# Kernel optimization log

Measured on AMD Instinct MI355X. Metric: run time of the kernel, lower is better.

## Reference

```python
"""Hybrid decoder layer with parallel head groups (Hymba-style integration).

Each layer has two sub-layers, each with sandwich RMSNorm and adaLN conditioning:
  1. Token mixing: one combined input projection whose columns are split between
     (A) multi-head latent attention (DeepSeek-V3 style MLA: low-rank q and kv
     latents, decoupled shared rotary key, causal softmax attention swept in
     128-query blocks) and (B) a gated short causal convolution mixer
     (y = B * conv3(C * h)). Head-group outputs are concatenated and passed
     through one output projection.
  2. Channel mixing: gated MLP with a causal depthwise width-3 convolution over
     positions between the up-projection and the SiLU gate.
Every sub-layer: h = RMSNorm_pre(x) * (1 + scale) + shift; out = f(h);
x = x + gate * RMSNorm_post(out), with (shift, scale, gate) from c.

Inputs:  x (BATCH, SEQ, D_MODEL) f32, c (BATCH, D_MODEL) f32,
         positions (BATCH, SEQ) int32, per-layer weights stacked on a DEPTH axis.
Output:  (BATCH, SEQ, D_MODEL).
"""
import math
import jax, jax.numpy as jnp
from jax import lax
import numpy as np

D_MODEL = 2048
BATCH = 2
SEQ = 8192
DEPTH = 1

MIX_WIDTH = D_MODEL
CONV_WIDTH = MIX_WIDTH // 2
MLA_HEADS = 8
QK_NOPE_DIM = 128
QK_ROPE_DIM = 64
V_HEAD_DIM = 128
Q_LORA_RANK = 768
KV_LORA_RANK = 512
ROPE_THETA = 10000.0
Q_BLOCK = 128
D_FF = 5632
CONV_K = 3
RMS_EPS = 1e-6
N_MOD = 6

IN_SPLITS = (Q_LORA_RANK, KV_LORA_RANK, QK_ROPE_DIM, CONV_WIDTH, CONV_WIDTH, CONV_WIDTH)
IN_COLS = sum(IN_SPLITS)


def rms_norm(x, g):
    xf = x.astype(jnp.float32)
    y = xf * lax.rsqrt(jnp.mean(xf * xf, axis=-1, keepdims=True) + RMS_EPS)
    return (y * g.astype(jnp.float32)).astype(x.dtype)


def rope(x, cos, sin):
    x1, x2 = jnp.split(x, 2, axis=-1)
    return jnp.concatenate([x1 * cos - x2 * sin, x2 * cos + x1 * sin], axis=-1)


def causal_dwconv3(u, w, b):
    s = u.shape[1]
    up = jnp.pad(u, ((0, 0), (CONV_K - 1, 0), (0, 0)))
    return up[:, :s] * w[0] + up[:, 1:s + 1] * w[1] + u * w[2] + b


def mla_attention(q_nope, q_rope, k_nope, k_rope, v):
    b, s, h, _ = q_nope.shape
    nb = s // Q_BLOCK
    scale = 1.0 / math.sqrt(QK_NOPE_DIM + QK_ROPE_DIM)
    k_idx = jnp.arange(s)
    neg = jnp.finfo(jnp.float32).min

    def blockify(t):
        return t.reshape(b, nb, Q_BLOCK, *t.shape[2:]).swapaxes(0, 1)

    def one_block(args):
        qn, qr, i = args
        sc = (jnp.einsum('bqhd,bkhd->bhqk', qn, k_nope)
              + jnp.einsum('bqhd,bkd->bhqk', qr, k_rope)).astype(jnp.float32) * scale
        q_idx = i * Q_BLOCK + jnp.arange(Q_BLOCK)
        mask = k_idx[None, :] <= q_idx[:, None]
        sc = jnp.where(mask, sc, neg)
        p = jax.nn.softmax(sc, axis=-1).astype(v.dtype)
        return jnp.einsum('bhqk,bkhd->bqhd', p, v)

    out = lax.map(one_block, (blockify(q_nope), blockify(q_rope), jnp.arange(nb)))
    return out.swapaxes(0, 1).reshape(b, s, h * V_HEAD_DIM)


def setup_inputs(seed: int = 0) -> dict:
    key = jax.random.key(seed)
    ks = jax.random.split(key, 24)
    f32 = jnp.float32

    def nrm(k, shape, fan_in):
        return jax.random.normal(k, shape, f32) * (fan_in ** -0.5)

    def gain(k, n):
        return 1.0 + 0.02 * jax.random.normal(k, (DEPTH, n), f32)

    x = jax.random.normal(ks[0], (BATCH, SEQ, D_MODEL), f32)
    c = jax.random.normal(ks[1], (BATCH, D_MODEL), f32)
    offset = jax.random.randint(ks[2], (BATCH, 1), 0, 1024, dtype=jnp.int32)
    positions = offset + jnp.arange(SEQ, dtype=jnp.int32)[None, :]
    return {
        "x": x,
        "c": c,
        "positions": positions,
        "w_ada": nrm(ks[3], (DEPTH, D_MODEL, N_MOD * D_MODEL), D_MODEL),
        "b_ada": 0.02 * jax.random.normal(ks[4], (DEPTH, N_MOD * D_MODEL), f32),
        "g_pre_mix": gain(ks[5], D_MODEL),
        "g_post_mix": gain(ks[6], D_MODEL),
        "w_in": nrm(ks[7], (DEPTH, D_MODEL, IN_COLS), D_MODEL),
        "g_q": gain(ks[8], Q_LORA_RANK),
        "w_uq": nrm(ks[9], (DEPTH, Q_LORA_RANK, MLA_HEADS * (QK_NOPE_DIM + QK_ROPE_DIM)), Q_LORA_RANK),
        "g_kv": gain(ks[10], KV_LORA_RANK),
        "w_ukv": nrm(ks[11], (DEPTH, KV_LORA_RANK, MLA_HEADS * (QK_NOPE_DIM + V_HEAD_DIM)), KV_LORA_RANK),
        "conv_w_mix": nrm(ks[12], (DEPTH, CONV_K, CONV_WIDTH), CONV_K),
        "conv_b_mix": 0.02 * jax.random.normal(ks[13], (DEPTH, CONV_WIDTH), f32),
        "w_o": nrm(ks[14], (DEPTH, MIX_WIDTH, D_MODEL), MIX_WIDTH),
        "g_pre_ffn": gain(ks[15], D_MODEL),
        "g_post_ffn": gain(ks[16], D_MODEL),
        "w_up": nrm(ks[17], (DEPTH, D_MODEL, 2 * D_FF), D_MODEL),
        "conv_w_ffn": nrm(ks[18], (DEPTH, CONV_K, 2 * D_FF), CONV_K),
        "conv_b_ffn": 0.02 * jax.random.normal(ks[19], (DEPTH, 2 * D_FF), f32),
        "w_down": nrm(ks[20], (DEPTH, D_FF, D_MODEL), D_FF),
    }


def reference(x, c, positions, w_ada, b_ada, g_pre_mix, g_post_mix, w_in, g_q, w_uq,
              g_kv, w_ukv, conv_w_mix, conv_b_mix, w_o, g_pre_ffn, g_post_ffn,
              w_up, conv_w_ffn, conv_b_ffn, w_down):
    b, s, _ = x.shape
    inv_freq = 1.0 / (ROPE_THETA ** (jnp.arange(0, QK_ROPE_DIM, 2, dtype=jnp.float32) / QK_ROPE_DIM))
    ang = positions.astype(jnp.float32)[..., None] * inv_freq
    cos = jnp.cos(ang).astype(x.dtype)
    sin = jnp.sin(ang).astype(x.dtype)
    c_act = jax.nn.silu(c)
    cut = np.cumsum(IN_SPLITS)[:-1].tolist()

    for l in range(DEPTH):
        mod = c_act @ w_ada[l] + b_ada[l]
        sh_m, sc_m, gt_m, sh_f, sc_f, gt_f = [m[:, None, :] for m in jnp.split(mod, N_MOD, axis=-1)]

        h = rms_norm(x, g_pre_mix[l]) * (1.0 + sc_m) + sh_m
        proj = h @ w_in[l]
        q_lat, kv_lat, k_rope, gate_b, gate_c, conv_in = jnp.split(proj, cut, axis=-1)

        q = (rms_norm(q_lat, g_q[l]) @ w_uq[l]).reshape(b, s, MLA_HEADS, QK_NOPE_DIM + QK_ROPE_DIM)
        q_nope, q_rope = q[..., :QK_NOPE_DIM], q[..., QK_NOPE_DIM:]
        q_rope = rope(q_rope, cos[:, :, None, :], sin[:, :, None, :])
        k_rope = rope(k_rope, cos, sin)
        kv = (rms_norm(kv_lat, g_kv[l]) @ w_ukv[l]).reshape(b, s, MLA_HEADS, QK_NOPE_DIM + V_HEAD_DIM)
        k_nope, v = kv[..., :QK_NOPE_DIM], kv[..., QK_NOPE_DIM:]
        attn_out = mla_attention(q_nope, q_rope, k_nope, k_rope, v)

        conv_out = gate_b * causal_dwconv3(gate_c * conv_in, conv_w_mix[l], conv_b_mix[l])

        mix = jnp.concatenate([attn_out, conv_out], axis=-1) @ w_o[l]
        x = x + gt_m * rms_norm(mix, g_post_mix[l])

        h = rms_norm(x, g_pre_ffn[l]) * (1.0 + sc_f) + sh_f
        u = causal_dwconv3(h @ w_up[l], conv_w_ffn[l], conv_b_ffn[l])
        a, g = jnp.split(u, 2, axis=-1)
        y = (jax.nn.silu(g) * a) @ w_down[l]
        x = x + gt_f * rms_norm(y, g_post_ffn[l])
    return x
```

## Files before the change

kernel.hip:

```cpp
#include <hip/hip_runtime.h>
#include <hip/hip_cooperative_groups.h>
#include <cstdio>
#include <cstdint>
namespace cg = cooperative_groups;

constexpr int BATCH = 2, SEQ = 8192, DM = 2048, M = BATCH * SEQ;
constexpr int QL = 768, KVL = 512, ROPE = 64, CW = 1024, INC = 4416, INP = 4608;
constexpr int NH = 8, DQK = 192, NQ = NH * DQK  , NKV = NH * 256  ;
constexpr int DFF = 5632, NUP = 2 * DFF;
constexpr int NMODC = 6 * DM;
constexpr float RMS_EPS = 1e-6f;
constexpr int PC_Q = 0, PC_KV = 768, PC_GB = 1280, PC_GC = 2304, PC_CI = 3328, PC_KR = 4352;
constexpr int UP_TA = 20, UP_TB = 24;

constexpr size_t MiB = 1u << 20;
constexpr size_t WS_WUP = 0, WS_WDN = 44 * MiB, WS_MOD = 66 * MiB;
constexpr size_t WS_XN = 68 * MiB;
constexpr size_t WS_WIN = 132 * MiB, WS_WUQ = 150 * MiB, WS_WUKV = 153 * MiB, WS_WO = 155 * MiB, WS_CS = 163 * MiB;
constexpr size_t WS_PROJ = 168 * MiB;
constexpr size_t WS_QN = 312 * MiB, WS_KVN = 336 * MiB, WS_KR = 352 * MiB, WS_Q = 354 * MiB, WS_KV = 402 * MiB;
constexpr size_t WS_U = 132 * MiB;
constexpr size_t WS_ACT = 324 * MiB;
constexpr size_t WS_Y = 132 * MiB;
constexpr size_t WS_END = 500 * MiB;
// ... 203 lines not shown
#undef PG8_MMA
#undef PG8_WAIT_V
#undef PG8_WAIT_L
#undef PG8_BAR
#undef PG8_SCHED
}
}
namespace att {
constexpr int NW = 8, QBLK = 32, KVBLK = 64, QB = NW * QBLK, DV = 128;
constexpr int KROW = 400;
constexpr int SHM_K = KVBLK * KROW, SHM_V = KVBLK * DV * 2;
constexpr int OFF_V = 0, OFF_K = 2 * SHM_V, OFF_WS = OFF_K + 2 * SHM_K, LDS_BYTES = OFF_WS + NW * 64 * 4;
constexpr float SCALE = 0.07216878364870322f;
constexpr float THR = 8.f;
#define SBAR() __builtin_amdgcn_sched_barrier(0)
__device__ __forceinline__ int v_st(int k, int c) { const int kk = (k & ~0xC) | ((k & 4) << 1) | ((k & 8) >> 1); return ((kk >> 3) * 4 + (c >> 5)) * 512 + ((kk & 7) * 32 + (c & 31)) * 2; }
__device__ __forceinline__ int v_rd_base(int lane) { return ((lane & 3) << 3) | (((lane >> 2) & 3) << 6) | (((lane >> 4) & 1) << 5) | (((lane >> 5) & 1) << 8); }
constexpr int v_rd_off(int d0, int ks, int half) { return d0 * 512 + ks * 4096 + half * 2048; }
__device__ __forceinline__ int crow(int r, int hi) { return (r & 3) + 8 * (r >> 2) + 4 * hi; }
__device__ __forceinline__ unsigned cvtpk(float lo, float hi) { unsigned r; asm volatile("v_cvt_pk_bf16_f32 %0, %1, %2" : "=v"(r) : "v"(lo), "v"(hi)); return r; }
__device__ __forceinline__ void mask_tile(f32x16& p0, f32x16& p1, int dq) {
    const float NEG = -__builtin_inff();
#pragma unroll
    for (int r = 0; r < 16; ++r) { const int c = (r & 3) + 8 * (r >> 2);
        if (dq - c < 0) p0[r] = NEG;
        if (dq - c - 32 < 0) p1[r] = NEG; }
}
__device__ __forceinline__ void partialSM(f32x16& p0, f32x16& p1, float& m_reg, float& mn, float& alpha) {
    float pmax = p0[0];
#pragma unroll
    for (int r = 1; r < 16; ++r) pmax = fmaxf(pmax, p0[r]);
#pragma unroll
    for (int r = 0; r < 16; ++r) pmax = fmaxf(pmax, p1[r]);
    { auto rr = __builtin_amdgcn_permlane32_swap(__float_as_uint(pmax), __float_as_uint(pmax), false, false);
      pmax = fmaxf(__uint_as_float(rr[0]), __uint_as_float(rr[1])); }
    constexpr float C2 = 1.4426950408889634f * SCALE;
    if (__builtin_expect(__all((pmax - m_reg) * SCALE <= THR), 1)) { mn = m_reg; alpha = 1.f; }
    else { mn = fmaxf(m_reg, pmax); alpha = __builtin_amdgcn_exp2f((m_reg - mn) * C2); m_reg = mn; }
    const float mnL = -mn * C2;
#pragma unroll
    for (int r = 0; r < 16; ++r) p0[r] = fmaf(p0[r], C2, mnL);
#pragma unroll
    for (int r = 0; r < 16; ++r) p1[r] = fmaf(p1[r], C2, mnL);
#pragma unroll
    for (int r = 0; r < 16; ++r) p0[r] = __builtin_amdgcn_exp2f(p0[r]);
}
__device__ __forceinline__ void finishSM(f32x16& p0, f32x16& p1, float alpha, float& l_reg, bf16x8& pa0, bf16x8& pa1, bf16x8& pa2, bf16x8& pa3) {
#pragma unroll
    for (int r = 0; r < 16; ++r) p1[r] = __builtin_amdgcn_exp2f(p1[r]);
    float ps = 0;
#pragma unroll
    for (int r = 0; r < 16; ++r) ps += p0[r];
#pragma unroll
    for (int r = 0; r < 16; ++r) ps += p1[r];
    { auto rr = __builtin_amdgcn_permlane32_swap(__float_as_uint(ps), __float_as_uint(ps), false, false);
      ps = __uint_as_float(rr[0]) + __uint_as_float(rr[1]); }
    l_reg = l_reg * alpha + ps;
#define PK4(P, B_, OUT) do { unsigned a0 = cvtpk(P[B_+0], P[B_+1]), a1 = cvtpk(P[B_+2], P[B_+3]);                          \
        unsigned b0 = cvtpk(P[B_+4], P[B_+5]), b1 = cvtpk(P[B_+6], P[B_+7]);                                             \
        auto r0 = __builtin_amdgcn_permlane32_swap(a0, b0, false, false); auto r1 = __builtin_amdgcn_permlane32_swap(a1, b1, false, false); \
        u32x4 w = {r0[0], r1[0], r0[1], r1[1]}; OUT = *reinterpret_cast<bf16x8*>(&w); } while (0)
    PK4(p0, 0, pa0); PK4(p0, 8, pa1); PK4(p1, 0, pa2); PK4(p1, 8, pa3);
#undef PK4
}
__device__ __forceinline__ void qkt(f32x16& p0, f32x16& p1, const char* Kb, int r32, int hi, const bf16x8* qr) {
    p0 = f32x16{}; p1 = f32x16{};
    const char* a = Kb + r32 * KROW + hi * 16;
#pragma unroll
    for (int d0 = 0; d0 < 12; ++d0) {
        const bf16x8 b0 = *reinterpret_cast<const bf16x8*>(a + d0 * 32);
        const bf16x8 b1 = *reinterpret_cast<const bf16x8*>(a + d0 * 32 + 32 * KROW);
        p0 = __builtin_amdgcn_mfma_f32_32x32x16_bf16(b0, qr[d0], p0, 0, 0, 0);
        p1 = __builtin_amdgcn_mfma_f32_32x32x16_bf16(b1, qr[d0], p1, 0, 0, 0); }
}
__device__ __forceinline__ void pv_tile(f32x16* o, int vb0, bf16x8 pa0, bf16x8 pa1, bf16x8 pa2, bf16x8 pa3) {
#define TRRD(dst, off) asm volatile("ds_read_b64_tr_b16 %0, %1 offset:%2" : "=&v"(dst) : "v"(vb0), "i"(off) : "memory")
#define PV_D0(d0) do { s16x4 l0, l1, l2, l3, h0, h1, h2, h3; constexpr int b_ = v_rd_off(d0, 0, 0); \
        TRRD(l0, b_); TRRD(h0, b_ + 2048); TRRD(l1, b_ + 4096); TRRD(h1, b_ + 6144); TRRD(l2, b_ + 8192); TRRD(h2, b_ + 10240); TRRD(l3, b_ + 12288); TRRD(h3, b_ + 14336); \
        asm volatile("s_waitcnt lgkmcnt(0)" ::: "memory"); SBAR();   \
        o[d0] = __builtin_amdgcn_mfma_f32_32x32x16_bf16(pa0, (bf16x8){l0[0], l0[1], l0[2], l0[3], h0[0], h0[1], h0[2], h0[3]}, o[d0], 0, 0, 0);   \
        o[d0] = __builtin_amdgcn_mfma_f32_32x32x16_bf16(pa1, (bf16x8){l1[0], l1[1], l1[2], l1[3], h1[0], h1[1], h1[2], h1[3]}, o[d0], 0, 0, 0);   \
        o[d0] = __builtin_amdgcn_mfma_f32_32x32x16_bf16(pa2, (bf16x8){l2[0], l2[1], l2[2], l2[3], h2[0], h2[1], h2[2], h2[3]}, o[d0], 0, 0, 0);   \
        o[d0] = __builtin_amdgcn_mfma_f32_32x32x16_bf16(pa3, (bf16x8){l3[0], l3[1], l3[2], l3[3], h3[0], h3[1], h3[2], h3[3]}, o[d0], 0, 0, 0); } while (0)
    PV_D0(0); PV_D0(1); PV_D0(2); PV_D0(3);
#undef PV_D0
#undef TRRD
}
__device__ __forceinline__ void attn_unit(int b, int h, int qb, const bf16_t* __restrict__ Q, const bf16_t* __restrict__ KVp, const bf16_t* __restrict__ KR, bf16_t* __restrict__ O, char* lds) {
    int tid_o = threadIdx.x; asm volatile("" : "+v"(tid_o)); const int tid = tid_o, wid = __builtin_amdgcn_readfirstlane(tid >> 6), lane = tid & 63, r32 = lane & 31, hi = lane >> 5;
    const size_t rowbase = (size_t)b * SEQ; const int q0 = qb * QB;
    char* V_lds = lds + OFF_V; char* K_lds = lds + OFF_K;
    float* ws = (float*)(lds + OFF_WS) + wid * 64; float* li_l = ws; float* al_l = ws + 32;
    bf16x8 qr[12];
    { const bf16_t* Qw = Q + (rowbase + q0 + wid * QBLK + r32) * NQ + h * DQK + hi * 8;
#pragma unroll
      for (int d0 = 0; d0 < 12; ++d0) qr[d0] = *reinterpret_cast<const bf16x8*>(Qw + d0 * 16); }
    const bf16_t* ksrc[3]; int kstr[3], kdst[3];
#pragma unroll
    for (int i = 0; i < 3; ++i) { const int c = tid + 512 * i, kr = c / 24, kc = c - kr * 24;
        if (kc < 16) { ksrc[i] = KVp + (rowbase + kr) * NKV + h * 256 + kc * 8; kstr[i] = KVBLK * NKV; }
        else { ksrc[i] = KR + (rowbase + kr) * 64 + (kc - 16) * 8; kstr[i] = KVBLK * 64; }
        kdst[i] = kr * KROW + kc * 16; }
    const int sr = tid >> 4, sc = (tid & 15) * 8;
    const bf16_t* vsrc = KVp + (rowbase + sr) * NKV + h * 256 + 128 + sc;
    const int vst0 = v_st(sr, sc), vst1 = v_st(32 + sr, sc);
    const int vb0 = (int)(uintptr_t)V_lds + v_rd_base(lane);
    const int NT = 4 * qb + 4;
    const int qlo = q0 + wid * QBLK, qm = qlo + r32 - 4 * hi;
    bf16x8 sk0, sk1, sk2, sv0, sv1;
#define SLOAD(t) do { sk0 = *reinterpret_cast<const bf16x8*>(ksrc[0] + (size_t)(t) * kstr[0]); sk1 = *reinterpret_cast<const bf16x8*>(ksrc[1] + (size_t)(t) * kstr[1]); \
        sk2 = *reinterpret_cast<const bf16x8*>(ksrc[2] + (size_t)(t) * kstr[2]); \
        sv0 = *reinterpret_cast<const bf16x8*>(vsrc + (size_t)(t) * KVBLK * NKV); sv1 = *reinterpret_cast<const bf16x8*>(vsrc + (size_t)(t) * KVBLK * NKV + 32 * NKV); } while (0)
#define SWRITE(bf) do { *reinterpret_cast<bf16x8*>(K_lds + (bf) * SHM_K + kdst[0]) = sk0; *reinterpret_cast<bf16x8*>(K_lds + (bf) * SHM_K + kdst[1]) = sk1; \
        *reinterpret_cast<bf16x8*>(K_lds + (bf) * SHM_K + kdst[2]) = sk2; \
        *reinterpret_cast<bf16x8*>(V_lds + (bf) * SHM_V + vst0) = sv0; *reinterpret_cast<bf16x8*>(V_lds + (bf) * SHM_V + vst1) = sv1; } while (0)
    SLOAD(0); SWRITE(0); __syncthreads();
    float m_reg = -1e30f, l_reg = 0.f; f32x16 o[4];
#pragma unroll
    for (int d = 0; d < 4; ++d) o[d] = f32x16{};
    for (int t = 0; t < NT; ++t) {
        const int cur = t & 1;
        if (t + 1 < NT) { SLOAD(t + 1); } SBAR();
        f32x16 p0, p1; float mn, alpha; bf16x8 pa0, pa1, pa2, pa3;
        qkt(p0, p1, K_lds + cur * SHM_K, r32, hi, qr);
        const int kb = t * KVBLK;
        if (kb + KVBLK - 1 > qlo) mask_tile(p0, p1, qm - kb);
        partialSM(p0, p1, m_reg, mn, alpha);
        if (__any(alpha < 1.f)) { if (hi == 0) al_l[r32] = alpha; asm volatile("s_waitcnt lgkmcnt(0)" ::: "memory");
#pragma unroll
            for (int d_ = 0; d_ < 4; ++d_)
#pragma unroll
                for (int r = 0; r < 16; ++r) o[d_][r] *= al_l[crow(r, hi)]; }
        finishSM(p0, p1, alpha, l_reg, pa0, pa1, pa2, pa3); SBAR();
        pv_tile(o, vb0 + cur * SHM_V, pa0, pa1, pa2, pa3);
        if (t + 1 < NT) { SWRITE(cur ^ 1); }
        __syncthreads();
    }
    if (hi == 0) li_l[r32] = l_reg; asm volatile("s_waitcnt lgkmcnt(0)" ::: "memory");
    float rli[16];
#pragma unroll
    for (int r = 0; r < 16; ++r) rli[r] = __builtin_amdgcn_rcpf(li_l[crow(r, hi)]);
    bf16_t* Ow = O + (rowbase + q0 + wid * QBLK) * DM + h * DV;
#pragma unroll
    for (int r = 0; r < 16; ++r) { const int orow = crow(r, hi);
#pragma unroll
        for (int d0 = 0; d0 < 4; ++d0) { const float v = o[d0][r] * rli[r]; const float vn = __shfl_xor(v, 1);
            if ((r32 & 1) == 0) *(unsigned*)(Ow + (size_t)orow * DM + d0 * 32 + r32) = cvtpk(v, vn); } }
    __syncthreads();
#undef SLOAD
#undef SWRITE
}
#undef SBAR
}
using pg8::Gemm; using pg8::StaticOrder; using pg8::gemm_phase;
#define LDS_WAIT() asm volatile("s_waitcnt lgkmcnt(0)" ::: "memory")
constexpr int NWAVES = 8, NTHREADS = 512;
constexpr int LDS_BYTES = 135168;

__device__ __forceinline__ float wave_sum(float v) {
#pragma unroll
    for (int o = 1; o < 64; o <<= 1) v += __shfl_xor(v, o);
    return v;
}
__device__ __forceinline__ unsigned pk2(float lo, float hi) { return pg8::cvt_pk_bf16(lo, hi); }
__device__ __forceinline__ float bflo(unsigned u) { return __uint_as_float(u << 16); }
__device__ __forceinline__ float bfhi(unsigned u) { return __uint_as_float(u & 0xffff0000u); }
__device__ __forceinline__ void unpack8(const u32x4 w, float* f) { f[0] = bflo(w.x); f[1] = bfhi(w.x); f[2] = bflo(w.y); f[3] = bfhi(w.y); f[4] = bflo(w.z); f[5] = bfhi(w.z); f[6] = bflo(w.w); f[7] = bfhi(w.w); }
__device__ __forceinline__ u32x4 pack8f(const float* f) { u32x4 w; w.x = pk2(f[0], f[1]); w.y = pk2(f[2], f[3]); w.z = pk2(f[4], f[5]); w.w = pk2(f[6], f[7]); return w; }

template <int MAP> __device__ __forceinline__ int wmap(int n) {
    if (MAP == 1) { return n < 1280 ? n : (n < 1344 ? n + (PC_KR - 1280) : n - 64); }
    if (MAP == 2) { const int h = n / 192, w = n - h * 192; if (w < 128) return n; const int j = w - 128;
                    return h * 192 + 128 + (j < 32 ? 2 * j : 2 * (j - 32) + 1); }
    if (MAP == 3) { if (n < DFF) return (n >> 7) * 256 + (n & 127); const int n2 = n - DFF; return (n2 >> 7) * 256 + 128 + (n2 & 127); }
    return n;
}
template <int MAP> __device__ __forceinline__ void transpose_item(const float* __restrict__ W, int K, int N, bf16_t* __restrict__ WT, LAS float* scr, int item, int lane) {
    const int nblk = N / 32, kb = item / nblk, nb = item - kb * nblk, k0 = 64 * kb, n0 = 32 * nb;
    { const int lr = lane >> 3, lc = (lane & 7) * 4; f32x4 v[8];
#pragma unroll
      for (int i = 0; i < 8; ++i) v[i] = *(const f32x4*)(W + (size_t)(k0 + i * 8 + lr) * N + n0 + lc);
#pragma unroll
      for (int i = 0; i < 8; ++i) { LAS float* sp = scr + (i * 8 + lr) * 33 + lc; sp[0] = v[i][0]; sp[1] = v[i][1]; sp[2] = v[i][2]; sp[3] = v[i][3]; } }
    LDS_WAIT(); asm volatile("" ::: "memory");
    const int c = lane & 7;
#pragma unroll
    for (int j = 0; j < 4; ++j) { const int n = (lane >> 3) + 8 * j; const LAS float* s = scr + (8 * c) * 33 + n;
        u32x4 o; o.x = pk2(s[0 * 33], s[1 * 33]); o.y = pk2(s[2 * 33], s[3 * 33]); o.z = pk2(s[4 * 33], s[5 * 33]); o.w = pk2(s[6 * 33], s[7 * 33]);
        *(u32x4*)(WT + (size_t)wmap<MAP>(n0 + n) * K + k0 + 8 * c) = o; }
    LDS_WAIT(); asm volatile("" ::: "memory");
}

struct Args {
    const float* x; const float* c; const int* pos; const float* w_ada; const float* b_ada; const float* g_pre_mix; const float* g_post_mix;
    const float* w_in; const float* g_q; const float* w_uq; const float* g_kv; const float* w_ukv; const float* conv_w_mix; const float* conv_b_mix;
    const float* w_o; const float* g_pre_ffn; const float* g_post_ffn; const float* w_up; const float* conv_w_ffn; const float* conv_b_ffn; const float* w_down;
    float* out; unsigned char* ws;
};

__device__ __forceinline__ void ph_prologue(const Args& a, LAS unsigned char* lds, int G) {
    int tid_o = threadIdx.x; asm volatile("" : "+v"(tid_o)); const int tid = tid_o, lane = tid & 63, wave = tid >> 6;
    unsigned char* ws = a.ws;
    float* MOD = (float*)(ws + WS_MOD);
    for (int it = blockIdx.x; it < NMODC / 64; it += G) {
        LAS float* red = (LAS float*)lds;
        const int kg = tid >> 4, l16 = tid & 15, col = it * 64 + l16 * 4;
        f32x4 a0 = {0.f, 0.f, 0.f, 0.f}, a1 = {0.f, 0.f, 0.f, 0.f};
#pragma unroll 8
        for (int i = 0; i < 64; ++i) { const int k = kg + 32 * i;
            const f32x4 w = *(const f32x4*)(a.w_ada + (size_t)k * NMODC + col);
            const float c0 = a.c[k], c1 = a.c[DM + k];
            const float s0 = c0 / (1.f + __expf(-c0)), s1 = c1 / (1.f + __expf(-c1));
            a0 += w * s0; a1 += w * s1; }
        LAS float* rp = red + (kg * 16 + l16) * 8;
        rp[0] = a0[0]; rp[1] = a0[1]; rp[2] = a0[2]; rp[3] = a0[3]; rp[4] = a1[0]; rp[5] = a1[1]; rp[6] = a1[2]; rp[7] = a1[3];
        __syncthreads();
        if (tid < 128) { const int b = tid >> 6, cc = tid & 63; float s = 0.f;
            for (int g = 0; g < 32; ++g) s += red[(g * 16 + (cc >> 2)) * 8 + b * 4 + (cc & 3)];
            MOD[b * NMODC + it * 64 + cc] = s + a.b_ada[it * 64 + cc]; }
        __syncthreads();
    }
    LAS float* scr = (LAS float*)(lds + wave * 16384);
    const int gw = blockIdx.x * NWAVES + wave, NGW = G * NWAVES;
    bf16_t* WinT = (bf16_t*)(ws + WS_WIN); bf16_t* WuqT = (bf16_t*)(ws + WS_WUQ); bf16_t* WukvT = (bf16_t*)(ws + WS_WUKV);
    bf16_t* WoT = (bf16_t*)(ws + WS_WO); bf16_t* WupT = (bf16_t*)(ws + WS_WUP); bf16_t* WdnT = (bf16_t*)(ws + WS_WDN);
    constexpr int I_IN = (DM / 64) * (INC / 32), I_UQ = (QL / 64) * (NQ / 32), I_UKV = (KVL / 64) * (NKV / 32), I_O = (DM / 64) * (DM / 32), I_UP = (DM / 64) * (NUP / 32), I_DN = (DFF / 64) * (DM / 32);
    constexpr int NITEMS = I_IN + I_UQ + I_UKV + I_O + I_UP + I_DN;
    for (int it = gw; it < NITEMS; it += NGW) {
        int r = it;
        if (r < I_UP) { transpose_item<3>(a.w_up, DM, NUP, WupT, scr, r, lane); continue; } r -= I_UP;
        if (r < I_DN) { transpose_item<0>(a.w_down, DFF, DM, WdnT, scr, r, lane); continue; } r -= I_DN;
        if (r < I_IN) { transpose_item<1>(a.w_in, DM, INC, WinT, scr, r, lane); continue; } r -= I_IN;
        if (r < I_O) { transpose_item<0>(a.w_o, DM, DM, WoT, scr, r, lane); continue; } r -= I_O;
        if (r < I_UQ) { transpose_item<2>(a.w_uq, QL, NQ, WuqT, scr, r, lane); continue; } r -= I_UQ;
        transpose_item<0>(a.w_ukv, KVL, NKV, WukvT, scr, r, lane);
    }
    const int gt = blockIdx.x * NTHREADS + tid, NGT = G * NTHREADS;
    { u32x4* z = (u32x4*)(WinT + (size_t)INC * DM); const int nz = (INP - INC) * DM / 8;
      for (int i = gt; i < nz; i += NGT) z[i] = (u32x4){0u, 0u, 0u, 0u}; }
    { f32x2* CS = (f32x2*)(ws + WS_CS);
      for (int i = gt; i < M * 32; i += NGT) { const int row = i >> 5, j = i & 31;
          const float inv = 1.0f / exp2f((float)(2 * j) * (13.287712379549449f / 64.f));
          const float ang = (float)a.pos[row] * inv;
          const double rv = (double)ang * 0.15915494309189535; const float f = (float)(rv - __builtin_rint(rv));
          CS[i] = (f32x2){__builtin_amdgcn_cosf(f), __builtin_amdgcn_sinf(f)}; } }
}

__device__ __forceinline__ void ph_prenorm(const float* __restrict__ x, const float* __restrict__ g, const float* __restrict__ mod, int sh_i, int sc_i, bf16_t* __restrict__ XN, int gw, int NGW, int lane) {
    for (int row = gw; row < M; row += NGW) {
        const float* mb = mod + (row >= SEQ ? NMODC : 0);
        const f32x4* xr = (const f32x4*)(x + (size_t)row * DM) + lane;
        f32x4 v[8]; float ss = 0.f;
#pragma unroll
        for (int j = 0; j < 8; ++j) { v[j] = xr[64 * j]; ss += (v[j][0] * v[j][0] + v[j][1] * v[j][1]) + (v[j][2] * v[j][2] + v[j][3] * v[j][3]); }
        const float rstd = rsqrtf(wave_sum(ss) * (1.f / DM) + RMS_EPS);
#pragma unroll
        for (int j = 0; j < 8; ++j) { const int e = (lane + 64 * j) * 4;
            const f32x4 g4 = *(const f32x4*)(g + e), s4 = *(const f32x4*)(mb + sc_i * DM + e), h4 = *(const f32x4*)(mb + sh_i * DM + e);
            const f32x4 o = v[j] * rstd * g4 * (s4 + 1.f) + h4;
            *(u32x2*)(XN + (size_t)row * DM + e) = (u32x2){pk2(o[0], o[1]), pk2(o[2], o[3])}; }
    }
}

__device__ __forceinline__ void ph_mid(const Args& a, int gw, int NGW, int lane) {
    unsigned char* ws = a.ws;
    const bf16_t* PROJ = (const bf16_t*)(ws + WS_PROJ); const float* CS = (const float*)(ws + WS_CS);
    bf16_t* QN = (bf16_t*)(ws + WS_QN); bf16_t* KVN = (bf16_t*)(ws + WS_KVN); bf16_t* KR = (bf16_t*)(ws + WS_KR); bf16_t* MIXIN = (bf16_t*)(ws + WS_XN);
    for (int row = gw; row < M; row += NGW) {
        const bf16_t* pr = PROJ + (size_t)row * INP;
        {
            float f[3][4]; float ss = 0.f;
#pragma unroll
            for (int j = 0; j < 3; ++j) { const u32x2 w = *(const u32x2*)(pr + PC_Q + (lane + 64 * j) * 4);
                f[j][0] = bflo(w.x); f[j][1] = bfhi(w.x); f[j][2] = bflo(w.y); f[j][3] = bfhi(w.y);
                ss += (f[j][0] * f[j][0] + f[j][1] * f[j][1]) + (f[j][2] * f[j][2] + f[j][3] * f[j][3]); }
            const float rstd = rsqrtf(wave_sum(ss) * (1.f / QL) + RMS_EPS);
#pragma unroll
            for (int j = 0; j < 3; ++j) { const int e = (lane + 64 * j) * 4; const f32x4 g4 = *(const f32x4*)(a.g_q + e);
                *(u32x2*)(QN + (size_t)row * QL + e) = (u32x2){pk2(f[j][0] * rstd * g4[0], f[j][1] * rstd * g4[1]), pk2(f[j][2] * rstd * g4[2], f[j][3] * rstd * g4[3])}; }
        }
        {
            float f[8]; unpack8(*(const u32x4*)(pr + PC_KV + lane * 8), f); float ss = 0.f;
#pragma unroll
            for (int i = 0; i < 8; ++i) ss += f[i] * f[i];
            const float rstd = rsqrtf(wave_sum(ss) * (1.f / KVL) + RMS_EPS);
            const f32x4 g0 = *(const f32x4*)(a.g_kv + lane * 8), g1 = *(const f32x4*)(a.g_kv + lane * 8 + 4);
#pragma unroll
            for (int i = 0; i < 4; ++i) { f[i] *= rstd * g0[i]; f[4 + i] *= rstd * g1[i]; }
            *(u32x4*)(KVN + (size_t)row * KVL + lane * 8) = pack8f(f);
        }
        if (lane < 32) {
            const float x1 = __uint_as_float((unsigned)pr[PC_KR + lane] << 16), x2 = __uint_as_float((unsigned)pr[PC_KR + 32 + lane] << 16);
            const f32x2 cs = *(const f32x2*)(CS + (size_t)row * 64 + 2 * lane);
            *(unsigned*)(KR + (size_t)row * 64 + 2 * lane) = pk2(x1 * cs.x - x2 * cs.y, x2 * cs.x + x1 * cs.y);
        }
        const int tt = row & (SEQ - 1);
#pragma unroll
        for (int j = 0; j < 2; ++j) {
            const int c0 = lane * 8 + 512 * j;
            float gb[8], p0[8], p1[8], p2[8], t0[8], t1[8];
            unpack8(*(const u32x4*)(pr + PC_GB + c0), gb);
            unpack8(*(const u32x4*)(pr + PC_GC + c0), t0); unpack8(*(const u32x4*)(pr + PC_CI + c0), t1);
#pragma unroll
            for (int i = 0; i < 8; ++i) p0[i] = t0[i] * t1[i];
            if (tt >= 1) { unpack8(*(const u32x4*)(pr - INP + PC_GC + c0), t0); unpack8(*(const u32x4*)(pr - INP + PC_CI + c0), t1); }
#pragma unroll
            for (int i = 0; i < 8; ++i) p1[i] = tt >= 1 ? t0[i] * t1[i] : 0.f;
            if (tt >= 2) { unpack8(*(const u32x4*)(pr - 2 * INP + PC_GC + c0), t0); unpack8(*(const u32x4*)(pr - 2 * INP + PC_CI + c0), t1); }
#pragma unroll
            for (int i = 0; i < 8; ++i) p2[i] = tt >= 2 ? t0[i] * t1[i] : 0.f;
            float o[8];
#pragma unroll
            for (int i = 0; i < 8; ++i) { const float w0 = a.conv_w_mix[c0 + i], w1 = a.conv_w_mix[CW + c0 + i], w2 = a.conv_w_mix[2 * CW + c0 + i], bb = a.conv_b_mix[c0 + i];
                o[i] = gb[i] * (w0 * p2[i] + w1 * p1[i] + w2 * p0[i] + bb); }
            *(u32x4*)(MIXIN + (size_t)row * DM + CW + c0) = pack8f(o);
        }
    }
}

__device__ __forceinline__ void ph_post_mix(const Args& a, int gw, int NGW, int lane) {
    unsigned char* ws = a.ws; const bf16_t* MIX = (const bf16_t*)(ws + WS_PROJ); const float* mod = (const float*)(ws + WS_MOD); bf16_t* XN2 = (bf16_t*)(ws + WS_XN);
    for (int row = gw; row < M; row += NGW) {
        const float* mb = mod + (row >= SEQ ? NMODC : 0);
        const f32x4* xr = (const f32x4*)(a.x + (size_t)row * DM) + 2 * lane;
        f32x4 v[8], xv[8]; float ss = 0.f;
#pragma unroll
        for (int j = 0; j < 4; ++j) { const u32x4 w = *(const u32x4*)(MIX + (size_t)row * DM + (lane + 64 * j) * 8); xv[2 * j] = xr[128 * j]; xv[2 * j + 1] = xr[128 * j + 1];
            v[2 * j] = (f32x4){bflo(w.x), bfhi(w.x), bflo(w.y), bfhi(w.y)}; v[2 * j + 1] = (f32x4){bflo(w.z), bfhi(w.z), bflo(w.w), bfhi(w.w)}; }
#pragma unroll
        for (int j = 0; j < 8; ++j) ss += (v[j][0] * v[j][0] + v[j][1] * v[j][1]) + (v[j][2] * v[j][2] + v[j][3] * v[j][3]);
        const float rstd = rsqrtf(wave_sum(ss) * (1.f / DM) + RMS_EPS);
        float ss2 = 0.f;
#pragma unroll
        for (int j = 0; j < 8; ++j) { const int e = (lane + 64 * (j >> 1)) * 8 + (j & 1) * 4;
            const f32x4 g4 = *(const f32x4*)(a.g_post_mix + e), gt = *(const f32x4*)(mb + 2 * DM + e);
            const f32x4 x1 = xv[j] + gt * (v[j] * rstd * g4);
            *(f32x4*)(a.out + (size_t)row * DM + e) = x1; v[j] = x1;
            ss2 += (x1[0] * x1[0] + x1[1] * x1[1]) + (x1[2] * x1[2] + x1[3] * x1[3]); }
        const float rstd2 = rsqrtf(wave_sum(ss2) * (1.f / DM) + RMS_EPS);
#pragma unroll
        for (int j = 0; j < 4; ++j) { const int e = (lane + 64 * j) * 8; f32x4 o[2];
#pragma unroll
            for (int hh = 0; hh < 2; ++hh) { const f32x4 g4 = *(const f32x4*)(a.g_pre_ffn + e + 4 * hh), s4 = *(const f32x4*)(mb + 4 * DM + e + 4 * hh), h4 = *(const f32x4*)(mb + 3 * DM + e + 4 * hh);
                o[hh] = v[2 * j + hh] * rstd2 * g4 * (s4 + 1.f) + h4; }
            *(u32x4*)(XN2 + (size_t)row * DM + e) = (u32x4){pk2(o[0][0], o[0][1]), pk2(o[0][2], o[0][3]), pk2(o[1][0], o[1][1]), pk2(o[1][2], o[1][3])}; }
    }
}

__device__ __forceinline__ void ph_act(const Args& a, int t0, int ntiles, int gt, int NGT) {
    unsigned char* ws = a.ws; const bf16_t* U = (const bf16_t*)(ws + WS_U); bf16_t* ACT = (bf16_t*)(ws + WS_ACT);
    const int Np = ntiles * 256, nch = ntiles * 16, total = (M / 8) * nch;
    for (int idx = gt; idx < total; idx += NGT) {
        const int rb = idx / nch, ch = idx - rb * nch, tile = ch >> 4, cc = ch & 15;
        const int ucol = tile * 256 + cc * 8, acol = (t0 + tile) * 128 + cc * 8;
        float wa[3][8], wg[3][8], ba[8], bg[8];
#pragma unroll
        for (int k = 0; k < 3; ++k) {
            const f32x4 q0 = *(const f32x4*)(a.conv_w_ffn + k * NUP + acol), q1 = *(const f32x4*)(a.conv_w_ffn + k * NUP + acol + 4);
            const f32x4 r0 = *(const f32x4*)(a.conv_w_ffn + k * NUP + DFF + acol), r1 = *(const f32x4*)(a.conv_w_ffn + k * NUP + DFF + acol + 4);
#pragma unroll
            for (int i = 0; i < 4; ++i) { wa[k][i] = q0[i]; wa[k][4 + i] = q1[i]; wg[k][i] = r0[i]; wg[k][4 + i] = r1[i]; } }
        { const f32x4 q0 = *(const f32x4*)(a.conv_b_ffn + acol), q1 = *(const f32x4*)(a.conv_b_ffn + acol + 4);
          const f32x4 r0 = *(const f32x4*)(a.conv_b_ffn + DFF + acol), r1 = *(const f32x4*)(a.conv_b_ffn + DFF + acol + 4);
#pragma unroll
          for (int i = 0; i < 4; ++i) { ba[i] = q0[i]; ba[4 + i] = q1[i]; bg[i] = r0[i]; bg[4 + i] = r1[i]; } }
        const int r0w = rb * 8; const bool first = (r0w & (SEQ - 1)) == 0;
        float a1[8], a2[8], g1[8], g2[8];
#pragma unroll
        for (int i = 0; i < 8; ++i) { a1[i] = 0.f; a2[i] = 0.f; g1[i] = 0.f; g2[i] = 0.f; }
        if (!first) { const bf16_t* up = U + (size_t)(r0w - 2) * Np + ucol;
            unpack8(*(const u32x4*)up, a2); unpack8(*(const u32x4*)(up + 128), g2); unpack8(*(const u32x4*)(up + Np), a1); unpack8(*(const u32x4*)(up + Np + 128), g1); }
#pragma unroll
        for (int r = 0; r < 8; ++r) { const bf16_t* up = U + (size_t)(r0w + r) * Np + ucol;
            float a0[8], g0[8], o[8]; unpack8(*(const u32x4*)up, a0); unpack8(*(const u32x4*)(up + 128), g0);
#pragma unroll
            for (int i = 0; i < 8; ++i) { const float ua = wa[0][i] * a2[i] + wa[1][i] * a1[i] + wa[2][i] * a0[i] + ba[i];
                const float ug = wg[0][i] * g2[i] + wg[1][i] * g1[i] + wg[2][i] * g0[i] + bg[i];
                o[i] = ua * ug * __builtin_amdgcn_rcpf(1.f + __expf(-ug)); a2[i] = a1[i]; a1[i] = a0[i]; g2[i] = g1[i]; g1[i] = g0[i]; }
            *(u32x4*)(ACT + (size_t)(r0w + r) * DFF + acol) = pack8f(o); }
    }
}

__device__ __forceinline__ void ph_final(const Args& a, int gw, int NGW, int lane) {
    unsigned char* ws = a.ws; const bf16_t* Y = (const bf16_t*)(ws + WS_Y); const float* mod = (const float*)(ws + WS_MOD);
    for (int row = gw; row < M; row += NGW) {
        const float* mb = mod + (row >= SEQ ? NMODC : 0);
        const f32x4* xr = (const f32x4*)(a.out + (size_t)row * DM) + 2 * lane;
        f32x4 v[8], xv[8]; float ss = 0.f;
#pragma unroll
        for (int j = 0; j < 4; ++j) { const u32x4 w = *(const u32x4*)(Y + (size_t)row * DM + (lane + 64 * j) * 8); xv[2 * j] = xr[128 * j]; xv[2 * j + 1] = xr[128 * j + 1];
            v[2 * j] = (f32x4){bflo(w.x), bfhi(w.x), bflo(w.y), bfhi(w.y)}; v[2 * j + 1] = (f32x4){bflo(w.z), bfhi(w.z), bflo(w.w), bfhi(w.w)}; }
#pragma unroll
        for (int j = 0; j < 8; ++j) ss += (v[j][0] * v[j][0] + v[j][1] * v[j][1]) + (v[j][2] * v[j][2] + v[j][3] * v[j][3]);
        const float rstd = rsqrtf(wave_sum(ss) * (1.f / DM) + RMS_EPS);
#pragma unroll
        for (int j = 0; j < 8; ++j) { const int e = (lane + 64 * (j >> 1)) * 8 + (j & 1) * 4;
            const f32x4 g4 = *(const f32x4*)(a.g_post_ffn + e), gt = *(const f32x4*)(mb + 5 * DM + e);
            *(f32x4*)(a.out + (size_t)row * DM + e) = xv[j] + gt * (v[j] * rstd * g4); }
    }
}

#ifndef PROBE_THIN
#define PROBE_THIN 1
#endif
#ifndef PROBE_ATT
#define PROBE_ATT 1
#endif
__global__ void __launch_bounds__(NTHREADS, 2) mega_fwd(Args a) {
    extern __shared__ __attribute__((aligned(16))) unsigned char lds_raw[];
    cg::grid_group grid = cg::this_grid();
    LAS unsigned char* lds = (LAS unsigned char*)lds_raw;
    const int tid = threadIdx.x, lane = tid & 63, wave = __builtin_amdgcn_readfirstlane(tid >> 6);
    const int G = gridDim.x, bid = blockIdx.x;
    const int gw = bid * NWAVES + wave, NGW = G * NWAVES, gt = bid * NTHREADS + tid, NGT = G * NTHREADS;
    unsigned char* ws = a.ws;
    bf16_t* XN = (bf16_t*)(ws + WS_XN);

    ph_prologue(a, lds, G);
    grid.sync();
    for (int rep = 0; rep < PROBE_THIN; ++rep) ph_prenorm(a.x, a.g_pre_mix, (const float*)(ws + WS_MOD), 0, 1, XN, gw, NGW, lane);
    grid.sync();
    {
        Gemm g{XN, (const bf16_t*)(ws + WS_WIN), M, INP, DM}; StaticOrder S; S.init(M, INP, G, bid);
        pg8::EpiBf16 E{(bf16_t*)(ws + WS_PROJ), INP};
        gemm_phase<pg8::EpiBf16, StaticOrder, true, true>(lds, g, S, E);
    }
    grid.sync();
    for (int rep = 0; rep < PROBE_THIN; ++rep) ph_mid(a, gw, NGW, lane);
    grid.sync();
    {
        Gemm g{(const bf16_t*)(ws + WS_QN), (const bf16_t*)(ws + WS_WUQ), M, NQ, QL}; StaticOrder S; S.init(M, NQ, G, bid);
        pg8::EpiQ E{(bf16_t*)(ws + WS_Q), (const float*)(ws + WS_CS)};
        gemm_phase<pg8::EpiQ, StaticOrder, true, true>(lds, g, S, E);
        Gemm g2{(const bf16_t*)(ws + WS_KVN), (const bf16_t*)(ws + WS_WUKV), M, NKV, KVL}; StaticOrder S2; S2.init(M, NKV, G, bid);
        pg8::EpiBf16 E2{(bf16_t*)(ws + WS_KV), NKV};
        gemm_phase<pg8::EpiBf16, StaticOrder, true, true>(lds, g2, S2, E2);
    }
    grid.sync();
    {
        for (int rep = 0; rep < PROBE_ATT; ++rep)
        for (int L = bid; L < 256; L += G) {
            const int v = (L & 7) * 32 + (L >> 3), bh = v >> 4, s = v & 15;
            att::attn_unit(bh >> 3, bh & 7, 31 - s, (const bf16_t*)(ws + WS_Q), (const bf16_t*)(ws + WS_KV), (const bf16_t*)(ws + WS_KR), XN, (char*)lds_raw);
            att::attn_unit(bh >> 3, bh & 7, s, (const bf16_t*)(ws + WS_Q), (const bf16_t*)(ws + WS_KV), (const bf16_t*)(ws + WS_KR), XN, (char*)lds_raw);
        }
    }
    grid.sync();
    {
        Gemm g{XN, (const bf16_t*)(ws + WS_WO), M, DM, DM}; StaticOrder S; S.init(M, DM, G, bid);
        pg8::EpiBf16 E{(bf16_t*)(ws + WS_PROJ), DM};
        gemm_phase<pg8::EpiBf16, StaticOrder, true, true>(lds, g, S, E);
    }
    grid.sync();
    for (int rep = 0; rep < PROBE_THIN; ++rep) ph_post_mix(a, gw, NGW, lane);
    grid.sync();
    {
        Gemm g{XN, (const bf16_t*)(ws + WS_WUP), M, UP_TA * 256, DM}; StaticOrder S; S.init(M, UP_TA * 256, G, bid);
        pg8::EpiBf16 E{(bf16_t*)(ws + WS_U), UP_TA * 256};
        gemm_phase<pg8::EpiBf16, StaticOrder, true, true>(lds, g, S, E);
    }
    grid.sync();
    for (int rep = 0; rep < PROBE_THIN; ++rep) ph_act(a, 0, UP_TA, gt, NGT);
    grid.sync();
    {
        Gemm g{XN, (const bf16_t*)(ws + WS_WUP) + (size_t)UP_TA * 256 * DM, M, UP_TB * 256, DM}; StaticOrder S; S.init(M, UP_TB * 256, G, bid);
        pg8::EpiBf16 E{(bf16_t*)(ws + WS_U), UP_TB * 256};
        gemm_phase<pg8::EpiBf16, StaticOrder, true, true>(lds, g, S, E);
    }
    grid.sync();
    for (int rep = 0; rep < PROBE_THIN; ++rep) ph_act(a, UP_TA, UP_TB, gt, NGT);
    grid.sync();
    {
        Gemm g{(const bf16_t*)(ws + WS_ACT), (const bf16_t*)(ws + WS_WDN), M, DM, DFF}; StaticOrder S; S.init(M, DM, G, bid);
        pg8::EpiBf16 E{(bf16_t*)(ws + WS_Y), DM};
        gemm_phase<pg8::EpiBf16, StaticOrder, true, true>(lds, g, S, E);
    }
    grid.sync();
    ph_final(a, gw, NGW, lane);
}

extern "C" void kernel_launch(void* const* d_in, const int* in_sizes, int n_in, void* d_out, int out_size, void* d_ws, size_t ws_size, hipStream_t stream) {
    static int grid = 0;
    if (grid == 0) {
        if (n_in != 21 || in_sizes[0] != M * DM || out_size != M * DM || ws_size < WS_END) {
            fprintf(stderr, "kernel_launch: unexpected shapes (n_in %d, in0 %d, out %d, ws %zu; need ws >= %zu)\n", n_in, n_in > 0 ? in_sizes[0] : -1, out_size, ws_size, (size_t)WS_END); grid = -1; return; }
        int dev = 0, cus = 0, per_cu = 0;
        (void)hipGetDevice(&dev);
        (void)hipDeviceGetAttribute(&cus, hipDeviceAttributeMultiprocessorCount, dev);
        if (hipFuncSetAttribute((const void*)mega_fwd, hipFuncAttributeMaxDynamicSharedMemorySize, LDS_BYTES) != hipSuccess) { fprintf(stderr, "kernel_launch: hipFuncSetAttribute failed\n"); grid = -1; return; }
        if (hipOccupancyMaxActiveBlocksPerMultiprocessor(&per_cu, (const void*)mega_fwd, NTHREADS, LDS_BYTES) != hipSuccess || per_cu < 1) { fprintf(stderr, "kernel_launch: occupancy query failed (%d)\n", per_cu); (void)hipGetLastError(); per_cu = 1; }
        grid = cus * per_cu;
        fprintf(stderr, "kernel_launch: %d CUs x %d workgroups\n", cus, per_cu);
    }
    if (grid < 0) return;
    Args a{};
    a.x = (const float*)d_in[0]; a.c = (const float*)d_in[1]; a.pos = (const int*)d_in[2]; a.w_ada = (const float*)d_in[3]; a.b_ada = (const float*)d_in[4];
    a.g_pre_mix = (const float*)d_in[5]; a.g_post_mix = (const float*)d_in[6]; a.w_in = (const float*)d_in[7]; a.g_q = (const float*)d_in[8]; a.w_uq = (const float*)d_in[9];
    a.g_kv = (const float*)d_in[10]; a.w_ukv = (const float*)d_in[11]; a.conv_w_mix = (const float*)d_in[12]; a.conv_b_mix = (const float*)d_in[13]; a.w_o = (const float*)d_in[14];
    a.g_pre_ffn = (const float*)d_in[15]; a.g_post_ffn = (const float*)d_in[16]; a.w_up = (const float*)d_in[17]; a.conv_w_ffn = (const float*)d_in[18]; a.conv_b_ffn = (const float*)d_in[19];
    a.w_down = (const float*)d_in[20]; a.out = (float*)d_out; a.ws = (unsigned char*)d_ws;
    void* args[] = {&a};
    hipError_t e = hipLaunchCooperativeKernel((const void*)mega_fwd, dim3(grid), dim3(NTHREADS), args, LDS_BYTES, stream);
    if (e != hipSuccess) fprintf(stderr, "kernel_launch: cooperative launch failed: %s (grid %d)\n", hipGetErrorString(e), grid);
}
```

Measured before the change: 2.471 ms.

## Replace cooperative grid.sync with hierarchical per-XCD atomic barrier

Replaces every grid-wide cooperative sync in the persistent megakernel with a two-level barrier: workgroups first arrive on a per-XCD counter, then one leader per XCD arrives on a top-level counter, and generation words release the waiters. The intent is to cut the cost of global synchronisation across chiplets by keeping most of the atomic traffic local to each XCD. A memset of the barrier region is added before each launch, along with a spin timeout. The risk is subtle memory-ordering or deadlock bugs, and the first barrier pays an extra discovery pass over the per-XCD counts.

```diff
diff --git a/kernel.hip b/kernel.hip
--- a/kernel.hip
+++ b/kernel.hip
@@ -379,6 +379,73 @@
 }
 #undef SBAR
 }
+#define XB_TMO      128
+#define XB_XCNT(j)  (256  + 64 * (j))
+#define XB_XSUB(j)  (1280 + 64 * (j))
+#define XB_XGEN(j)  (2304 + 64 * (j))
+#define XB_TOP      3328
+#define XB_TOPGEN   3392
+#define XCD_BAR_WORDS 3456
+#define XB_SPIN_CAP (1u << 18)
+
+__device__ __forceinline__ unsigned xb_ld(unsigned* p)              { return __hip_atomic_load(p, __ATOMIC_RELAXED, __HIP_MEMORY_SCOPE_AGENT); }
+__device__ __forceinline__ unsigned xb_add(unsigned* p, unsigned v) { return __hip_atomic_fetch_add(p, v, __ATOMIC_RELAXED, __HIP_MEMORY_SCOPE_AGENT); }
+__device__ __forceinline__ unsigned xb_xcc_id() { return (unsigned)__builtin_amdgcn_s_getreg((3 << 11) | 20) & 0xFu; }
+#define XB_SPIN(cond, bar) do { unsigned _sp = 0; while (cond) { __builtin_amdgcn_s_sleep(1); \
+    if ((++_sp & 255u) == 0u) { if (xb_ld(&(bar)[XB_TMO])) break; if (_sp > XB_SPIN_CAP) { atomicAdd(&(bar)[XB_TMO], 1u); break; } } } } while (0)
+
+struct XcdBarrier {
+    unsigned* bar; unsigned x;
+    volatile LAS unsigned* st;
+};
+
+__device__ __forceinline__ XcdBarrier xcd_barrier_post(unsigned* bar, volatile LAS unsigned* st) {
+    XcdBarrier b; b.bar = bar; b.x = xb_xcc_id(); b.st = st;
+    if (threadIdx.x == 0) (void)xb_add(&bar[XB_XCNT(b.x)], 1u);
+    return b;
+}
+__device__ __forceinline__ void xcd_barrier_complete(unsigned* bar, unsigned x, unsigned& nloc, unsigned& nx) {
+    const unsigned G = gridDim.x * gridDim.y * gridDim.z;
+    unsigned sum, cnt, mine, sp = 0u;
+    for (;;) {
+        sum = 0u; cnt = 0u; mine = 0u;
+#pragma unroll
+        for (unsigned j = 0; j < 16; ++j) { const unsigned c = xb_ld(&bar[XB_XCNT(j)]); sum += c; cnt += (c > 0u) ? 1u : 0u; mine = (j == x) ? c : mine; }
+        if (sum == G) break;
+        __builtin_amdgcn_s_sleep(1);
+        if ((++sp & 255u) == 0u) { if (xb_ld(&bar[XB_TMO])) break; if (sp > XB_SPIN_CAP) { atomicAdd(&bar[XB_TMO], 1u); break; } }
+    }
+    nloc = mine > 0u ? mine : 1u; nx = cnt > 0u ? cnt : 1u;
+}
+
+__device__ __forceinline__ void xcd_barrier(const XcdBarrier& b) {
+    asm volatile("s_waitcnt vmcnt(0)" ::: "memory");
+    __syncthreads();
+    if (threadIdx.x == 0) {
+        unsigned* bar = b.bar;
+        __builtin_amdgcn_s_waitcnt(0);
+        unsigned nloc = b.st[0], nx = b.st[1];
+        if (nloc == 0u) { xcd_barrier_complete(bar, b.x, nloc, nx); b.st[0] = nloc; b.st[1] = nx; }
+        const unsigned old = xb_add(&bar[XB_XSUB(b.x)], 1u);
+        const unsigned gen = old / nloc;
+        if (old + 1u == (gen + 1u) * nloc) {
+            __builtin_amdgcn_fence(__ATOMIC_RELEASE, "agent");
+            asm volatile("s_waitcnt vmcnt(0)" ::: "memory");
+            const unsigned og = xb_add(&bar[XB_TOP], 1u);
+            const unsigned tg = og / nx;
+            if (og + 1u == (tg + 1u) * nx) xb_add(&bar[XB_TOPGEN], 1u);
+            else XB_SPIN(xb_ld(&bar[XB_TOPGEN]) == tg, bar);
+            __builtin_amdgcn_fence(__ATOMIC_ACQUIRE, "agent");
+            xb_add(&bar[XB_XGEN(b.x)], 1u);
+            asm volatile("s_waitcnt vmcnt(0)" ::: "memory");
+        } else {
+            XB_SPIN(xb_ld(&bar[XB_XGEN(b.x)]) == gen, bar);
+            __builtin_amdgcn_fence(__ATOMIC_ACQUIRE, "agent");
+            asm volatile("s_waitcnt vmcnt(0)" ::: "memory");
+        }
+    }
+    __syncthreads();
+}
 using pg8::Gemm; using pg8::StaticOrder; using pg8::gemm_phase;
 #define LDS_WAIT() asm volatile("s_waitcnt lgkmcnt(0)" ::: "memory")
 constexpr int NWAVES = 8, NTHREADS = 512;
@@ -633,6 +700,8 @@
 #ifndef PROBE_ATT
 #define PROBE_ATT 1
 #endif
+constexpr int LDS_MISC = 131072 + 256;
+constexpr size_t WS_BAR = 67 * MiB, BAR_BYTES = 16384;
 __global__ void __launch_bounds__(NTHREADS, 2) mega_fwd(Args a) {
     extern __shared__ __attribute__((aligned(16))) unsigned char lds_raw[];
     cg::grid_group grid = cg::this_grid();
@@ -642,19 +711,25 @@
     const int gw = bid * NWAVES + wave, NGW = G * NWAVES, gt = bid * NTHREADS + tid, NGT = G * NTHREADS;
     unsigned char* ws = a.ws;
     bf16_t* XN = (bf16_t*)(ws + WS_XN);
+    volatile LAS unsigned* misc = (volatile LAS unsigned*)(lds + LDS_MISC);
+    if (tid < 2) misc[tid] = 0u;
+    __syncthreads();
+    const XcdBarrier xbar = xcd_barrier_post((unsigned*)(ws + WS_BAR), misc);
+    if (a.out == nullptr) grid.sync();
+#define GRID_BAR() xcd_barrier(xbar)
 
     ph_prologue(a, lds, G);
-    grid.sync();
+    GRID_BAR();
     for (int rep = 0; rep < PROBE_THIN; ++rep) ph_prenorm(a.x, a.g_pre_mix, (const float*)(ws + WS_MOD), 0, 1, XN, gw, NGW, lane);
-    grid.sync();
+    GRID_BAR();
     {
         Gemm g{XN, (const bf16_t*)(ws + WS_WIN), M, INP, DM}; StaticOrder S; S.init(M, INP, G, bid);
         pg8::EpiBf16 E{(bf16_t*)(ws + WS_PROJ), INP};
         gemm_phase<pg8::EpiBf16, StaticOrder, true, true>(lds, g, S, E);
     }
-    grid.sync();
+    GRID_BAR();
     for (int rep = 0; rep < PROBE_THIN; ++rep) ph_mid(a, gw, NGW, lane);
-    grid.sync();
+    GRID_BAR();
     {
         Gemm g{(const bf16_t*)(ws + WS_QN), (const bf16_t*)(ws + WS_WUQ), M, NQ, QL}; StaticOrder S; S.init(M, NQ, G, bid);
         pg8::EpiQ E{(bf16_t*)(ws + WS_Q), (const float*)(ws + WS_CS)};
@@ -663,7 +738,7 @@
         pg8::EpiBf16 E2{(bf16_t*)(ws + WS_KV), NKV};
         gemm_phase<pg8::EpiBf16, StaticOrder, true, true>(lds, g2, S2, E2);
     }
-    grid.sync();
+    GRID_BAR();
     {
         for (int rep = 0; rep < PROBE_ATT; ++rep)
         for (int L = bid; L < 256; L += G) {
@@ -672,37 +747,37 @@
             att::attn_unit(bh >> 3, bh & 7, s, (const bf16_t*)(ws + WS_Q), (const bf16_t*)(ws + WS_KV), (const bf16_t*)(ws + WS_KR), XN, (char*)lds_raw);
         }
     }
-    grid.sync();
+    GRID_BAR();
     {
         Gemm g{XN, (const bf16_t*)(ws + WS_WO), M, DM, DM}; StaticOrder S; S.init(M, DM, G, bid);
         pg8::EpiBf16 E{(bf16_t*)(ws + WS_PROJ), DM};
         gemm_phase<pg8::EpiBf16, StaticOrder, true, true>(lds, g, S, E);
     }
-    grid.sync();
+    GRID_BAR();
     for (int rep = 0; rep < PROBE_THIN; ++rep) ph_post_mix(a, gw, NGW, lane);
-    grid.sync();
+    GRID_BAR();
     {
         Gemm g{XN, (const bf16_t*)(ws + WS_WUP), M, UP_TA * 256, DM}; StaticOrder S; S.init(M, UP_TA * 256, G, bid);
         pg8::EpiBf16 E{(bf16_t*)(ws + WS_U), UP_TA * 256};
         gemm_phase<pg8::EpiBf16, StaticOrder, true, true>(lds, g, S, E);
     }
-    grid.sync();
+    GRID_BAR();
     for (int rep = 0; rep < PROBE_THIN; ++rep) ph_act(a, 0, UP_TA, gt, NGT);
-    grid.sync();
+    GRID_BAR();
     {
         Gemm g{XN, (const bf16_t*)(ws + WS_WUP) + (size_t)UP_TA * 256 * DM, M, UP_TB * 256, DM}; StaticOrder S; S.init(M, UP_TB * 256, G, bid);
         pg8::EpiBf16 E{(bf16_t*)(ws + WS_U), UP_TB * 256};
         gemm_phase<pg8::EpiBf16, StaticOrder, true, true>(lds, g, S, E);
     }
-    grid.sync();
+    GRID_BAR();
     for (int rep = 0; rep < PROBE_THIN; ++rep) ph_act(a, UP_TA, UP_TB, gt, NGT);
-    grid.sync();
+    GRID_BAR();
     {
         Gemm g{(const bf16_t*)(ws + WS_ACT), (const bf16_t*)(ws + WS_WDN), M, DM, DFF}; StaticOrder S; S.init(M, DM, G, bid);
         pg8::EpiBf16 E{(bf16_t*)(ws + WS_Y), DM};
         gemm_phase<pg8::EpiBf16, StaticOrder, true, true>(lds, g, S, E);
     }
-    grid.sync();
+    GRID_BAR();
     ph_final(a, gw, NGW, lane);
 }
 
@@ -720,6 +795,7 @@
         fprintf(stderr, "kernel_launch: %d CUs x %d workgroups\n", cus, per_cu);
     }
     if (grid < 0) return;
+    if (hipMemsetAsync((char*)d_ws + WS_BAR, 0, BAR_BYTES, stream) != hipSuccess) { fprintf(stderr, "kernel_launch: memset failed\n"); return; }
     Args a{};
     a.x = (const float*)d_in[0]; a.c = (const float*)d_in[1]; a.pos = (const int*)d_in[2]; a.w_ada = (const float*)d_in[3]; a.b_ada = (const float*)d_in[4];
     a.g_pre_mix = (const float*)d_in[5]; a.g_post_mix = (const float*)d_in[6]; a.w_in = (const float*)d_in[7]; a.g_q = (const float*)d_in[8]; a.w_uq = (const float*)d_in[9];
```

Result: faster. 2.191 ms (-11.4%).
